# Optimization experiments

Measured on AMD Instinct MI355X. Metric: run time of the kernel, lower is better.

## Reference

```python
import math
import jax, jax.numpy as jnp
from jax import lax
import numpy as np

D_MODEL = 1024
BATCH = 16
SEQ = 256
DEPTH = 2
DEC_BATCH = 2
DEC_SEQ = 1024
PAST_LEN = 512

GRID_W = 64
HEAD_DIM = 64
MIX_A = D_MODEL // 2
MIX_B = D_MODEL // 4
MIX_C = D_MODEL - MIX_A - MIX_B
N_HEADS_A = MIX_A // (2 * HEAD_DIM)
KEY_DIM_B = HEAD_DIM
VAL_DIM_B = HEAD_DIM
N_HEADS_B = MIX_B // VAL_DIM_B
N_HEADS_C = MIX_C // HEAD_DIM
N_KV_C = N_HEADS_C // 2
GQA_GROUP = N_HEADS_C // N_KV_C
D_FF = 4 * D_MODEL
Q_BLOCK = 128
CHUNK = 64
ROPE_THETA = 10000.0
ROPE_AXIS_PAIRS = HEAD_DIM // 4
ALPHA = (2 * DEPTH) ** 0.25
BETA = (8 * DEPTH) ** -0.25
LN_EPS = 1e-6
RMS_EPS = 1e-6
F_MIN = 1e-6
PROJ_SIZES = (MIX_A, MIX_A, MIX_A,
              N_HEADS_B * KEY_DIM_B, N_HEADS_B * KEY_DIM_B,
              N_HEADS_B * KEY_DIM_B,
              N_HEADS_B * VAL_DIM_B, N_HEADS_B * VAL_DIM_B,
              MIX_C, N_KV_C * HEAD_DIM, N_KV_C * HEAD_DIM)
N_IN = sum(PROJ_SIZES)


def _layernorm(x, g, b):
    xf = x.astype(jnp.float32)
    mu = jnp.mean(xf, axis=-1, keepdims=True)
    var = jnp.mean(jnp.square(xf - mu), axis=-1, keepdims=True)
    return ((xf - mu) * lax.rsqrt(var + LN_EPS)).astype(x.dtype) * g + b


def _rmsnorm(x, g):
    xf = x.astype(jnp.float32)
    y = xf * lax.rsqrt(jnp.mean(jnp.square(xf), axis=-1, keepdims=True) + RMS_EPS)
    return y.astype(x.dtype) * g


def _axial_rope_tables(n_tokens):
    rows = n_tokens // GRID_W
    row = jnp.repeat(jnp.arange(rows, dtype=jnp.float32), GRID_W)
    col = (jnp.arange(rows * GRID_W) % GRID_W).astype(jnp.float32)
    inv = ROPE_THETA ** (-jnp.arange(ROPE_AXIS_PAIRS, dtype=jnp.float32) / ROPE_AXIS_PAIRS)
    ang = jnp.concatenate([row[:, None] * inv, col[:, None] * inv], axis=-1)
    return jnp.cos(ang), jnp.sin(ang)


def _apply_rope(x, cos, sin):
    shp = x.shape
    bshape = (1, cos.shape[0]) + (1,) * (x.ndim - 3) + (cos.shape[1],)
    c, s = cos.reshape(bshape), sin.reshape(bshape)
    xf = x.astype(jnp.float32).reshape(shp[:-1] + (HEAD_DIM // 2, 2))
    x1, x2 = xf[..., 0], xf[..., 1]
    out = jnp.stack([x1 * c - x2 * s, x1 * s + x2 * c], axis=-1)
    return out.reshape(shp).astype(x.dtype)


def _query_block_sweep(fn, q):
    B, T = q.shape[:2]
    nb = T // Q_BLOCK
    qb = jnp.moveaxis(q.reshape((B, nb, Q_BLOCK) + q.shape[2:]), 1, 0)
    out = jnp.moveaxis(lax.map(fn, qb), 0, 1)
    return out.reshape((B, T) + out.shape[3:])


def _diff_attn_block(qb, k, v, lam):
    s = jnp.einsum('bqhmd,bkhmd->bhmqk', qb, k).astype(jnp.float32) * HEAD_DIM ** -0.5
    p = jax.nn.softmax(s, axis=-1)
    w = p[:, :, 0] - lam * p[:, :, 1]
    return jnp.einsum('bhqk,bkhe->bqhe', w.astype(v.dtype), v)


def _gqa_block(qb, k, v):
    s = jnp.einsum('bqngd,bknd->bngqk', qb, k).astype(jnp.float32) * HEAD_DIM ** -0.5
    p = jax.nn.softmax(s, axis=-1).astype(v.dtype)
    return jnp.einsum('bngqk,bknd->bqngd', p, v)


def _log_forget(x, lb):
    lb = lb.astype(jnp.float32)
    f = lb + (1.0 - lb) * jax.nn.sigmoid(x.astype(jnp.float32))
    return jnp.log(jnp.maximum(f, F_MIN))


def _hgrn2_scan(q, k, v, g, s0):
    B, T, H, DK = q.shape
    DV = v.shape[-1]
    nc = T // CHUNK

    def chunks(a):
        a = a.astype(jnp.float32).reshape((B, nc, CHUNK) + a.shape[2:])
        return jnp.moveaxis(a, 1, 0)

    causal = jnp.tril(jnp.ones((CHUNK, CHUNK), dtype=bool))[None, :, :, None, None]

    def step(S, xs):
        qc, kc, vc, gc = xs
        b = jnp.cumsum(gc, axis=1)
        o_inter = jnp.einsum('bthk,bhkv->bthv', qc * jnp.exp(b), S)
        diff = b[:, :, None] - b[:, None, :]
        decay = jnp.where(causal, jnp.exp(jnp.where(causal, diff, 0.0)), 0.0)
        attn = jnp.einsum('bthk,bshk,btshk->bths', qc, kc, decay)
        o_intra = jnp.einsum('bths,bshv->bthv', attn, vc)
        b_end = b[:, -1]
        S = jnp.exp(b_end)[..., None] * S + jnp.einsum(
            'bshk,bshv->bhkv', kc * jnp.exp(b_end[:, None] - b), vc)
        return S, o_inter + o_intra

    s_fin, o = lax.scan(step, s0.astype(jnp.float32), (chunks(q), chunks(k), chunks(v), chunks(g)))
    return jnp.moveaxis(o, 0, 1).reshape(B, T, H, DV), s_fin


def _token_mixer(h, lp, li, rope, ctx):
    B, T, _ = h.shape
    z = h @ lp['w_in']
    qa, ka, va, qb, fb_f, fb_b, ib, gb, qc, kc, vc = jnp.split(
        z, np.cumsum(PROJ_SIZES)[:-1].tolist(), axis=-1)
    qa = qa.reshape(B, T, N_HEADS_A, 2, HEAD_DIM)
    ka = ka.reshape(B, T, N_HEADS_A, 2, HEAD_DIM)
    va = va.reshape(B, T, N_HEADS_A, 2 * HEAD_DIM)
    qc = _rmsnorm(qc.reshape(B, T, N_HEADS_C, HEAD_DIM), lp['qnorm_g'])
    kc = _rmsnorm(kc.reshape(B, T, N_KV_C, HEAD_DIM), lp['knorm_g'])
    vc = vc.reshape(B, T, N_KV_C, HEAD_DIM)
    if ctx is None:
        ka_all, va_all, kc_all, vc_all = ka, va, kc, vc
        s0_f = s0_b = jnp.zeros((B, N_HEADS_B, KEY_DIM_B, VAL_DIM_B), jnp.float32)
    else:
        cos, sin = rope
        qa = _apply_rope(qa, cos, sin)
        qc = _apply_rope(qc, cos, sin)
        ka_all = jnp.concatenate([_apply_rope(ka, cos, sin), ctx[0]], axis=1)
        va_all = jnp.concatenate([va, ctx[1]], axis=1)
        kc_all = jnp.concatenate([_apply_rope(kc, cos, sin), ctx[2]], axis=1)
        vc_all = jnp.concatenate([vc, ctx[3]], axis=1)
        s0_f, s0_b = ctx[4], ctx[5]

    lam_init = 0.8 - 0.6 * math.exp(-0.3 * li)
    lam = (jnp.exp(jnp.sum(lp['lam_q1'].astype(jnp.float32) * lp['lam_k1'].astype(jnp.float32)))
           - jnp.exp(jnp.sum(lp['lam_q2'].astype(jnp.float32) * lp['lam_k2'].astype(jnp.float32)))
           + lam_init)
    oa = _query_block_sweep(lambda q: _diff_attn_block(q, ka_all, va_all, lam), qa)
    oa = _rmsnorm(oa, lp['subln_g']) * (1.0 - lam_init)

    g_f = _log_forget(fb_f, lp['lb_fwd']).reshape(B, T, N_HEADS_B, KEY_DIM_B)
    g_b = _log_forget(fb_b, lp['lb_bwd']).reshape(B, T, N_HEADS_B, KEY_DIM_B)
    qb = jax.nn.silu(qb).reshape(B, T, N_HEADS_B, KEY_DIM_B)
    vb = ib.reshape(B, T, N_HEADS_B, VAL_DIM_B)
    flip = lambda a: jnp.flip(a, axis=1)
    o_f, s_f = _hgrn2_scan(qb, -jnp.expm1(g_f), vb, g_f, s0_f)
    o_b, s_b = _hgrn2_scan(flip(qb), -jnp.expm1(flip(g_b)), flip(vb), flip(g_b), s0_b)
    ob = (o_f + flip(o_b)).astype(h.dtype)
    ob = _rmsnorm(ob, lp['gnorm_g']) * jax.nn.silu(gb.reshape(B, T, N_HEADS_B, VAL_DIM_B))

    oc = _query_block_sweep(lambda q: _gqa_block(q, kc_all, vc_all),
                            qc.reshape(B, T, N_KV_C, GQA_GROUP, HEAD_DIM))

    mixed = jnp.concatenate([oa.reshape(B, T, MIX_A), ob.reshape(B, T, MIX_B),
                             oc.reshape(B, T, MIX_C)], axis=-1)
    own = (ka, va, kc, vc, s_f.astype(h.dtype), s_b.astype(h.dtype))
    return mixed @ lp['w_out'], own


def _layer(x, mod, lp, li, rope, ctx):
    sh1, sc1, g1, sh2, sc2, g2 = jnp.split(mod, 6, axis=-1)
    m, own = _token_mixer(x * (1.0 + sc1) + sh1, lp, li, rope, ctx)
    x = _layernorm(ALPHA * x + g1 * m, lp['ln1_g'], lp['ln1_b'])
    hid = jnp.square(jax.nn.relu((x * (1.0 + sc2) + sh2) @ lp['w_ff1']))
    x = _layernorm(ALPHA * x + g2 * (hid @ lp['w_ff2']), lp['ln2_g'], lp['ln2_b'])
    return x, own


def setup_inputs(seed: int = 0) -> dict:
    key = jax.random.key(seed)
    ks = jax.random.split(key, 32)
    f32 = jnp.float32
    nrm = lambda k, shape, s=1.0: s * jax.random.normal(k, shape, f32)
    return {
        'x_prompt': nrm(ks[0], (BATCH, SEQ, D_MODEL)),
        'x_sample': nrm(ks[1], (DEC_BATCH, DEC_SEQ, D_MODEL)),
        'cache_a_k': nrm(ks[2], (DEC_BATCH, DEPTH, PAST_LEN, N_HEADS_A, 2, HEAD_DIM)),
        'cache_a_v': nrm(ks[3], (DEC_BATCH, DEPTH, PAST_LEN, N_HEADS_A, 2 * HEAD_DIM)),
        'cache_c_k': nrm(ks[4], (DEC_BATCH, DEPTH, PAST_LEN, N_KV_C, HEAD_DIM)),
        'cache_c_v': nrm(ks[5], (DEC_BATCH, DEPTH, PAST_LEN, N_KV_C, HEAD_DIM)),
        'state_b_fwd': nrm(ks[6], (DEC_BATCH, DEPTH, N_HEADS_B, KEY_DIM_B, VAL_DIM_B)),
        'state_b_bwd': nrm(ks[7], (DEC_BATCH, DEPTH, N_HEADS_B, KEY_DIM_B, VAL_DIM_B)),
        'c': nrm(ks[8], (DEC_BATCH, D_MODEL)),
        'c_ctx': nrm(ks[9], (D_MODEL,)),
        'w_ada': nrm(ks[10], (DEPTH, D_MODEL, 6 * D_MODEL), 0.5 * D_MODEL ** -0.5),
        'b_ada': nrm(ks[11], (DEPTH, 6 * D_MODEL), 0.02),
        'w_in': nrm(ks[12], (DEPTH, D_MODEL, N_IN), D_MODEL ** -0.5),
        'w_out': nrm(ks[13], (DEPTH, MIX_A + MIX_B + MIX_C, D_MODEL), BETA * (MIX_A + MIX_B + MIX_C) ** -0.5),
        'lam_q1': nrm(ks[14], (DEPTH, HEAD_DIM), 0.1),
        'lam_k1': nrm(ks[15], (DEPTH, HEAD_DIM), 0.1),
        'lam_q2': nrm(ks[16], (DEPTH, HEAD_DIM), 0.1),
        'lam_k2': nrm(ks[17], (DEPTH, HEAD_DIM), 0.1),
        'subln_g': 1.0 + nrm(ks[18], (DEPTH, 2 * HEAD_DIM), 0.02),
        'lb_logits_fwd': nrm(ks[19], (DEPTH, N_HEADS_B * KEY_DIM_B), 0.5),
        'lb_logits_bwd': nrm(ks[20], (DEPTH, N_HEADS_B * KEY_DIM_B), 0.5),
        'gnorm_g': 1.0 + nrm(ks[21], (DEPTH, VAL_DIM_B), 0.02),
        'qnorm_g': 1.0 + nrm(ks[22], (DEPTH, HEAD_DIM), 0.02),
        'knorm_g': 1.0 + nrm(ks[23], (DEPTH, HEAD_DIM), 0.02),
        'ln1_g': 1.0 + nrm(ks[24], (DEPTH, D_MODEL), 0.02),
        'ln1_b': nrm(ks[25], (DEPTH, D_MODEL), 0.02),
        'ln2_g': 1.0 + nrm(ks[26], (DEPTH, D_MODEL), 0.02),
        'ln2_b': nrm(ks[27], (DEPTH, D_MODEL), 0.02),
        'w_ff1': nrm(ks[28], (DEPTH, D_MODEL, D_FF), D_MODEL ** -0.5),
        'w_ff2': nrm(ks[29], (DEPTH, D_FF, D_MODEL), BETA * D_FF ** -0.5),
    }


def reference(x_prompt, x_sample, cache_a_k, cache_a_v, cache_c_k, cache_c_v, state_b_fwd,
              state_b_bwd, c, c_ctx, w_ada, b_ada, w_in, w_out, lam_q1, lam_k1, lam_q2, lam_k2,
              subln_g, lb_logits_fwd, lb_logits_bwd, gnorm_g, qnorm_g, knorm_g, ln1_g, ln1_b,
              ln2_g, ln2_b, w_ff1, w_ff2):
    sm_f = jax.nn.softmax(lb_logits_fwd.astype(jnp.float32), axis=0)
    sm_b = jax.nn.softmax(lb_logits_bwd.astype(jnp.float32), axis=0)
# ... rest of the reference not shown
```

## Files before the change

kernel.hip:

```cpp
#include <hip/hip_runtime.h>
#include <hip/hip_cooperative_groups.h>
#include <stdint.h>
#include <stdio.h>
namespace cg = cooperative_groups;

#ifndef MULTI_LAUNCH
#define MULTI_LAUNCH 0
#endif

#define DI __device__ __forceinline__
typedef unsigned short u16;
using bf16x8 = __attribute__((ext_vector_type(8))) short;
using f32x4 = __attribute__((ext_vector_type(4))) float;
typedef __bf16 bf2_t __attribute__((ext_vector_type(2)));
typedef float f2_t __attribute__((ext_vector_type(2)));
typedef unsigned u32x4 __attribute__((ext_vector_type(4)));
typedef unsigned u32x2 __attribute__((ext_vector_type(2)));

constexpr int D = 1024, NTOK = 6144, NCTX = 4096, NIN = 3328, DFF = 4096;
constexpr float ALPHA = 1.41421356237309515f;
constexpr float LOG2E = 1.44269504088896341f;
constexpr int LDS_BYTES = 75776;
constexpr int NPHASE = 18;

constexpr size_t O_WTIN = 0;
constexpr size_t O_WTOUT = O_WTIN + (size_t)2 * NIN * D * 2;
constexpr size_t O_WTFF1 = O_WTOUT + (size_t)2 * D * D * 2;
constexpr size_t O_WTFF2 = O_WTFF1 + (size_t)2 * DFF * D * 2;
constexpr size_t O_MODS = O_WTFF2 + (size_t)2 * D * DFF * 2;
constexpr size_t O_ROPE = O_MODS + (size_t)2 * 3 * 6144 * 4;
constexpr size_t O_QA = O_ROPE + (size_t)1024 * 32 * 2 * 4;
constexpr size_t O_KACTX = O_QA + (size_t)NTOK * 512 * 2;
constexpr size_t O_KALAT = O_KACTX + (size_t)NCTX * 512 * 2;
constexpr size_t O_VTACTX = O_KALAT + (size_t)2 * 2 * 1536 * 512 * 2;
constexpr size_t O_VTALAT = O_VTACTX + (size_t)16 * 4 * 128 * 256 * 2;
constexpr size_t O_QC = O_VTALAT + (size_t)2 * 2 * 4 * 128 * 1536 * 2;
constexpr size_t O_KCCTX = O_QC + (size_t)NTOK * 256 * 2;
constexpr size_t O_KCLAT = O_KCCTX + (size_t)NCTX * 128 * 2;
constexpr size_t O_VTCCTX = O_KCLAT + (size_t)2 * 2 * 1536 * 128 * 2;
constexpr size_t O_VTCLAT = O_VTCCTX + (size_t)16 * 2 * 64 * 256 * 2;
constexpr size_t O_KV = O_VTCLAT + (size_t)2 * 2 * 2 * 64 * 1536 * 2;
constexpr size_t O_DEC = O_KV + (size_t)768 * 4096 * 4;
constexpr size_t O_MIXED = O_DEC + (size_t)768 * 64 * 4;
constexpr size_t O_XPRE1 = O_MIXED + (size_t)NTOK * 1024 * 2;
constexpr size_t O_ST1 = O_XPRE1 + (size_t)NTOK * 1024 * 4;
constexpr size_t O_XPRE2 = O_ST1 + (size_t)NTOK * 32 * 4;
constexpr size_t O_ST2 = O_XPRE2 + (size_t)NTOK * 1024 * 4;
constexpr size_t O_ABF = O_ST2 + (size_t)NTOK * 32 * 4;
constexpr size_t O_HQ = O_ABF + (size_t)NTOK * 1024 * 2;
constexpr size_t O_HGF = O_HQ + (size_t)NTOK * 256 * 4;
constexpr size_t O_HGB = O_HGF + (size_t)NTOK * 256 * 4;
constexpr size_t O_HI = O_HGB + (size_t)NTOK * 256 * 4;
constexpr size_t O_HSG = O_HI + (size_t)NTOK * 256 * 4;
constexpr size_t O_OI = O_HSG + (size_t)NTOK * 256 * 4;
constexpr size_t O_QE = O_OI + (size_t)2 * NTOK * 256 * 4;
constexpr size_t O_END1 = O_QE + (size_t)2 * NTOK * 256 * 4;
constexpr size_t O_HID = O_HQ;
constexpr size_t O_END2 = O_HID + (size_t)NTOK * 4096 * 2;
static_assert(O_END2 <= O_END1, "HID alias must fit");
static_assert(O_END1 <= (size_t)256 * 1024 * 1024, "workspace too big");

constexpr size_t OUT_YP = 0, OUT_YS = 4194304, OUT_AK = 6291456, OUT_AV = 10485760, OUT_CK = 14680064,
                 OUT_CV = 15728640, OUT_SF = 16777216, OUT_SB = 17301504;

struct P {
  const float* in[30];
  float* out;
  char* ws;
};

DI unsigned pack2(float a, float b) {
  f2_t v = {a, b};
  bf2_t r = __builtin_convertvector(v, bf2_t);
  return __builtin_bit_cast(unsigned, r);
}
DI u16 f2bf(float x) { return (u16)(pack2(x, 0.f) & 0xffffu); }
DI float ex2(float x) { return __builtin_amdgcn_exp2f(x); }
DI float siluf(float x) { return x / (1.f + expf(-x)); }
DI float shx(float v, int m) { return __shfl_xor(v, m, 64); }
DI float red16(float x) {
  x += __builtin_bit_cast(float, __builtin_amdgcn_update_dpp(0, __builtin_bit_cast(int, x), 0xB1, 0xF, 0xF, true));
  x += __builtin_bit_cast(float, __builtin_amdgcn_update_dpp(0, __builtin_bit_cast(int, x), 0x4E, 0xF, 0xF, true));
  x += __builtin_bit_cast(float, __builtin_amdgcn_update_dpp(0, __builtin_bit_cast(int, x), 0x141, 0xF, 0xF, true));
  x += __builtin_bit_cast(float, __builtin_amdgcn_update_dpp(0, __builtin_bit_cast(int, x), 0x140, 0xF, 0xF, true));
  return x;
}
DI float xor1(float x) { return __builtin_bit_cast(float, __builtin_amdgcn_update_dpp(0, __builtin_bit_cast(int, x), 0xB1, 0xF, 0xF, true)); }
DI int ltid() { int t = threadIdx.x; asm volatile("" : "+v"(t)); return t; }
#define MFMA16(a, b, c) __builtin_amdgcn_mfma_f32_16x16x32_bf16((a), (b), (c), 0, 0, 0)

DI void p0_mod(const P& p, int item, char* smem) {
  float* ssilu = (float*)smem;
  float* red = ssilu + 3072;
  const int tid = ltid();
  __syncthreads();
  for (int i = tid; i < 3072; i += 256) {
    int w = i >> 10, k = i & 1023;
    float v = (w == 0) ? p.in[9][k] : p.in[8][(w - 1) * 1024 + k];
    ssilu[i] = siluf(v);
  }
  __syncthreads();
  const int li = item / 96, j0 = (item % 96) * 64;
  const int c4 = tid & 15, kp = tid >> 4;
  const float* W = p.in[10] + (size_t)li * 1024 * 6144 + j0 + c4 * 4;
  float4 a0 = {0, 0, 0, 0}, a1 = a0, a2 = a0;
#pragma unroll 16
  for (int kk = 0; kk < 64; ++kk) {
    int k = kp * 64 + kk;
    float4 w4 = *(const float4*)(W + (size_t)k * 6144);
    float s0 = ssilu[k], s1 = ssilu[1024 + k], s2 = ssilu[2048 + k];
    a0.x += s0 * w4.x; a0.y += s0 * w4.y; a0.z += s0 * w4.z; a0.w += s0 * w4.w;
    a1.x += s1 * w4.x; a1.y += s1 * w4.y; a1.z += s1 * w4.z; a1.w += s1 * w4.w;
    a2.x += s2 * w4.x; a2.y += s2 * w4.y; a2.z += s2 * w4.z; a2.w += s2 * w4.w;
  }
  *(float4*)(red + (kp * 3 + 0) * 64 + c4 * 4) = a0;
  *(float4*)(red + (kp * 3 + 1) * 64 + c4 * 4) = a1;
  *(float4*)(red + (kp * 3 + 2) * 64 + c4 * 4) = a2;
  __syncthreads();
  if (tid < 192) {
    int w = tid >> 6, c = tid & 63;
    float s = p.in[11][li * 6144 + j0 + c];
    for (int q = 0; q < 16; ++q) s += red[(q * 3 + w) * 64 + c];
    ((float*)(p.ws + O_MODS))[(li * 3 + w) * 6144 + j0 + c] = s;
  }
}

DI void p0_rope(const P& p, int item) {
  float* R = (float*)(p.ws + O_ROPE);
  for (int i = ltid(); i < 4096; i += 256) {
    int idx = item * 4096 + i;
    int t = idx >> 5, pp = idx & 31;
    float inv = powf(10000.f, -(float)(pp & 15) / 16.f);
    float pos = (pp < 16) ? (float)(t >> 6) : (float)(t & 63);
    float ang = pos * inv;
    R[idx * 2] = cosf(ang);
    R[idx * 2 + 1] = sinf(ang);
  }
}

DI void p0_copyk(const P& p, int item, bool isA) {
  const int W = isA ? 512 : 128;
  const float* src = isA ? p.in[2] : p.in[4];
  u16* dst = (u16*)(p.ws + (isA ? O_KALAT : O_KCLAT));
  for (int i = 0; i < 4; ++i) {
    size_t e = (size_t)item * 4096 + (size_t)(ltid() + 256 * i) * 4;
    float4 v = *(const float4*)(src + e);
    int c = (int)(e % W);
    size_t r = e / W;
    int pp = (int)(r % 512);
    int bl = (int)(r / 512);
    int b = bl >> 1, li = bl & 1;
    uint2 o;
    o.x = pack2(v.x, v.y);
    o.y = pack2(v.z, v.w);
    *(uint2*)(dst + ((size_t)((li * 2 + b) * 1536 + 1024 + pp)) * W + c) = o;
  }
}

struct TDesc { const float* src; int sstride; u16* dst; int dstride; };

DI TDesc tdesc(const P& p, int t) {
  constexpr int T_IN = 1664, T_OUT = 512, T_FF1 = 2048, T_FF2 = 2048, T_AV = 256;
  TDesc d;
  if (t < T_IN) {
    int li = t / 832, r = t % 832, kt = r / 52, nt = r % 52;
    d.src = p.in[12] + (size_t)li * 1024 * NIN + (size_t)(kt * 64) * NIN + nt * 64; d.sstride = NIN;
    d.dst = (u16*)(p.ws + O_WTIN) + (size_t)li * NIN * 1024 + (size_t)(nt * 64) * 1024 + kt * 64; d.dstride = 1024;
  } else if ((t -= T_IN) < T_OUT) {
    int li = t / 256, r = t % 256, kt = r / 16, nt = r % 16;
    d.src = p.in[13] + (size_t)li * 1024 * 1024 + (size_t)(kt * 64) * 1024 + nt * 64; d.sstride = 1024;
    d.dst = (u16*)(p.ws + O_WTOUT) + (size_t)li * 1024 * 1024 + (size_t)(nt * 64) * 1024 + kt * 64; d.dstride = 1024;
  } else if ((t -= T_OUT) < T_FF1) {
    int li = t / 1024, r = t % 1024, kt = r / 64, nt = r % 64;
    d.src = p.in[28] + (size_t)li * 1024 * DFF + (size_t)(kt * 64) * DFF + nt * 64; d.sstride = DFF;
    d.dst = (u16*)(p.ws + O_WTFF1) + (size_t)li * DFF * 1024 + (size_t)(nt * 64) * 1024 + kt * 64; d.dstride = 1024;
  } else if ((t -= T_FF1) < T_FF2) {
    int li = t / 1024, r = t % 1024, kt = r / 16, nt = r % 16;
    d.src = p.in[29] + (size_t)li * DFF * 1024 + (size_t)(kt * 64) * 1024 + nt * 64; d.sstride = 1024;
    d.dst = (u16*)(p.ws + O_WTFF2) + (size_t)li * 1024 * DFF + (size_t)(nt * 64) * DFF + kt * 64; d.dstride = DFF;
  } else if ((t -= T_FF2) < T_AV) {
    int bl = t / 64, r = t % 64, pt = r / 8, ct = r % 8;
    int b = bl >> 1, li = bl & 1;
    d.src = p.in[3] + ((size_t)bl * 512 + pt * 64) * 512 + ct * 64; d.sstride = 512;
    d.dst = (u16*)(p.ws + O_VTALAT) + ((size_t)(li * 2 + b) * 512 + ct * 64) * 1536 + 1024 + pt * 64; d.dstride = 1536;
  } else {
    t -= T_AV;
    int bl = t / 16, r = t % 16, pt = r / 2, ct = r % 2;
    int b = bl >> 1, li = bl & 1;
    d.src = p.in[5] + ((size_t)bl * 512 + pt * 64) * 128 + ct * 64; d.sstride = 128;
    d.dst = (u16*)(p.ws + O_VTCLAT) + ((size_t)(li * 2 + b) * 128 + ct * 64) * 1536 + 1024 + pt * 64; d.dstride = 1536;
  }
  return d;
}

DI void phase0(const P& p, char* smem) {
  constexpr int N_MOD = 192, N_ROPE = 8, N_AK = 256, N_CK = 64;
  constexpr int B_ROPE = N_MOD, B_AK = B_ROPE + N_ROPE, B_CK = B_AK + N_AK, B_T = B_CK + N_CK;
  constexpr int NTILES = 1664 + 512 + 2048 + 2048 + 256 + 64;
  for (int it = blockIdx.x; it < B_T; it += gridDim.x) {
    if (it < B_ROPE) p0_mod(p, it, smem);
    else if (it < B_AK) p0_rope(p, it - B_ROPE);
    else if (it < B_CK) p0_copyk(p, it - B_AK, true);
    else p0_copyk(p, it - B_CK, false);
  }
  float* tl = (float*)smem;
  const int tid = ltid();
  const int lr = tid >> 4, lc4 = tid & 15;
  const int c = tid >> 2, rs = tid & 3;
  int t = blockIdx.x;
  f32x4 v[4];
  TDesc cur;
  if (t < NTILES) {
    cur = tdesc(p, t);
#pragma unroll
    for (int i = 0; i < 4; ++i) v[i] = *(const f32x4*)(cur.src + (size_t)(lr + 16 * i) * cur.sstride + lc4 * 4);
  }
  while (t < NTILES) {
    __syncthreads();
#pragma unroll
    for (int i = 0; i < 4; ++i) {
      float* q = tl + (lr + 16 * i) * 65 + lc4 * 4;
      q[0] = v[i].x; q[1] = v[i].y; q[2] = v[i].z; q[3] = v[i].w;
    }
    const int tn = t + gridDim.x;
    TDesc nxt = cur;
    if (tn < NTILES) {
      nxt = tdesc(p, tn);
#pragma unroll
      for (int i = 0; i < 4; ++i) v[i] = *(const f32x4*)(nxt.src + (size_t)(lr + 16 * i) * nxt.sstride + lc4 * 4);
    }
    __syncthreads();
    u32x4 o0, o1;
    {
      const float* q = tl + (rs * 16) * 65 + c;
      o0.x = pack2(q[0 * 65], q[1 * 65]);   o0.y = pack2(q[2 * 65], q[3 * 65]);
      o0.z = pack2(q[4 * 65], q[5 * 65]);   o0.w = pack2(q[6 * 65], q[7 * 65]);
      o1.x = pack2(q[8 * 65], q[9 * 65]);   o1.y = pack2(q[10 * 65], q[11 * 65]);
      o1.z = pack2(q[12 * 65], q[13 * 65]); o1.w = pack2(q[14 * 65], q[15 * 65]);
    }
    u32x4* dp = (u32x4*)(cur.dst + (size_t)c * cur.dstride + rs * 16);
    dp[0] = o0;
    dp[1] = o1;
    cur = nxt;
    t = tn;
  }
}

struct GA {
  const float* alo;
  const float* ahi;
  const float* stats;
  const float* lng;
  const float* lnb;
  const float* mods;
  int sc_off, sh_off;
  const u16* a16;
  const u16* bt;
  int K, N;
  float* xout;
  float* sout;
  u16* hid;
};

DI void epi_inproj(const P& p, int li, f32x4 (&acc)[4][4], int R0, int C0);


template <int EPI>
DI void gemm_tile(const P& p, const GA& g, int li, int m0, int n0, char* smem) {
  const int tid = ltid(), lane = tid & 63, wid = tid >> 6, wr = wid >> 1, wc = wid & 1;
  const int l16 = lane & 15, q4 = lane >> 4;
  u16* sA0 = (u16*)smem;
  u16* sB0 = sA0 + 128 * 72;
  u16* sA1 = sB0 + 128 * 72;
  u16* sB1 = sA1 + 128 * 72;
  float2* sStat = (float2*)(smem + 73728);
  const int K = g.K;
  const int rtype = (m0 < NCTX) ? 0 : 1 + ((m0 - NCTX) >> 10);
  const float* modv = g.mods + rtype * 6144;
  const float* fsrc = (m0 < NCTX) ? g.alo + (size_t)m0 * 1024 : g.ahi + (size_t)(m0 - NCTX) * 1024;

  __syncthreads();
  if constexpr (EPI == 1) {
    if (g.stats != nullptr && tid < 128) {
      const float4* sp = (const float4*)(g.stats + (size_t)(m0 + tid) * 32);
      float s1 = 0.f, s2 = 0.f;
#pragma unroll
      for (int i = 0; i < 8; ++i) {
        float4 v = sp[i];
        s1 += v.x + v.z;
        s2 += v.y + v.w;
      }
      float mu = s1 * (1.f / 1024.f);
      float var = s2 * (1.f / 1024.f) - mu * mu;
      sStat[tid] = make_float2(mu, rsqrtf(fmaxf(var, 0.f) + 1e-6f));
    }
  }

  f32x4 acc[4][4];
#pragma unroll
  for (int i = 0; i < 4; ++i)
#pragma unroll
    for (int j = 0; j < 4; ++j) acc[i][j] = f32x4{0.f, 0.f, 0.f, 0.f};

  u32x4 ra0[4], rb0[4], ra1[4], rb1[4];
  const unsigned goff = (unsigned)(tid >> 3) * (unsigned)K + (unsigned)(tid & 7) * 8u;
  const unsigned loff = (unsigned)(tid >> 3) * 72u + (unsigned)(tid & 7) * 8u;
  const u16* abase = g.a16 + (size_t)m0 * K;
  const u16* bbase = g.bt + (size_t)n0 * K;
#define GLOAD(RA, RB, KT)                                                        \
  _Pragma("unroll") for (int i = 0; i < 4; ++i) {                                \
    RA[i] = *(const u32x4*)(abase + (size_t)(32 * i) * K + (KT) * 64 + goff);    \
    RB[i] = *(const u32x4*)(bbase + (size_t)(32 * i) * K + (KT) * 64 + goff);    \
  }
#define LSTORE(SA, SB, RA, RB)                                                   \
  _Pragma("unroll") for (int i = 0; i < 4; ++i) {                                \
    *(u32x4*)(SA + 32 * i * 72 + loff) = RA[i];                                  \
    *(u32x4*)(SB + 32 * i * 72 + loff) = RB[i];                                  \
  }
#define COMPUTE(SA, SB)                                                          \
  _Pragma("unroll") for (int s = 0; s < 2; ++s) {                                \
    bf16x8 af[4], bfr[4];                                                        \
    _Pragma("unroll") for (int i = 0; i < 4; ++i) {                              \
      af[i] = *(const bf16x8*)(SA + (wr * 64 + i * 16 + l16) * 72 + s * 32 + q4 * 8);  \
      bfr[i] = *(const bf16x8*)(SB + (wc * 64 + i * 16 + l16) * 72 + s * 32 + q4 * 8); \
    }                                                                            \
    _Pragma("unroll") for (int i = 0; i < 4; ++i)                                \
      _Pragma("unroll") for (int j = 0; j < 4; ++j) acc[i][j] = MFMA16(af[i], bfr[j], acc[i][j]); \
    __builtin_amdgcn_sched_barrier(0);                                           \
  }

  const int nk = K >> 6;
#define SB0 __builtin_amdgcn_sched_barrier(0)
  GLOAD(ra0, rb0, 0);
  SB0;
  GLOAD(ra1, rb1, 1);
  SB0;
  LSTORE(sA0, sB0, ra0, rb0);
  SB0;
  GLOAD(ra0, rb0, 2);
  SB0;
  __syncthreads();
#pragma unroll 1
  for (int kt = 0; kt < nk - 4; kt += 2) {
    SB0;
    LSTORE(sA1, sB1, ra1, rb1);
    SB0;
    GLOAD(ra1, rb1, kt + 3);
    SB0;
    COMPUTE(sA0, sB0);
    __syncthreads();
    SB0;
    LSTORE(sA0, sB0, ra0, rb0);
    SB0;
    GLOAD(ra0, rb0, kt + 4);
    SB0;
    COMPUTE(sA1, sB1);
    __syncthreads();
  }
  SB0;
  LSTORE(sA1, sB1, ra1, rb1);
  SB0;
  GLOAD(ra1, rb1, nk - 1);
  SB0;
  COMPUTE(sA0, sB0);
  __syncthreads();
  SB0;
  LSTORE(sA0, sB0, ra0, rb0);
  SB0;
  COMPUTE(sA1, sB1);
  __syncthreads();
  SB0;
  LSTORE(sA1, sB1, ra1, rb1);
  SB0;
  COMPUTE(sA0, sB0);
  __syncthreads();
  SB0;
  COMPUTE(sA1, sB1);
#undef GLOAD
#undef LSTORE
#undef COMPUTE
#undef SB0
  asm volatile("" ::: "memory");

  const int R0 = m0 + wr * 64, C0 = n0 + wc * 64;
  if constexpr (EPI == 0) {
    epi_inproj(p, li, acc, R0, C0);
  } else if constexpr (EPI == 1) {
    float gate[4], lg[4], lb[4];
#pragma unroll
    for (int j = 0; j < 4; ++j) {
      int col = C0 + j * 16 + l16;
      gate[j] = modv[g.sc_off + col];
      lg[j] = g.stats ? g.lng[col] : 1.f;
      lb[j] = g.stats ? g.lnb[col] : 0.f;
    }
#pragma unroll
    for (int i = 0; i < 4; ++i) {
#pragma unroll
      for (int r = 0; r < 4; ++r) {
        int lrow = wr * 64 + i * 16 + q4 * 4 + r;
        float mu = 0.f, rs = 1.f;
        if (g.stats != nullptr) {
          float2 st = sStat[lrow];
          mu = st.x;
          rs = st.y;
        }
        float s1 = 0.f, s2 = 0.f;
#pragma unroll
        for (int j = 0; j < 4; ++j) {
          int col = C0 + j * 16 + l16;
          float x = fsrc[(size_t)lrow * 1024 + col];
          x = (x - mu) * rs * lg[j] + lb[j];
          float v = ALPHA * x + gate[j] * acc[i][j][r];
          g.xout[(size_t)(m0 + lrow) * 1024 + col] = v;
          s1 += v;
          s2 += v * v;
        }
        s1 = red16(s1);
        s2 = red16(s2);
        if (l16 == 0) *(float2*)(g.sout + (size_t)(m0 + lrow) * 32 + (C0 >> 6) * 2) = make_float2(s1, s2);
      }
    }
  } else {
    float* sC = (float*)smem;
    __syncthreads();
#pragma unroll
    for (int i = 0; i < 4; ++i)
#pragma unroll
      for (int j = 0; j < 4; ++j)
#pragma unroll
        for (int r = 0; r < 4; ++r) sC[(wr * 64 + i * 16 + q4 * 4 + r) * 132 + wc * 64 + j * 16 + l16] = acc[i][j][r];
    __syncthreads();
    if constexpr (EPI == 1) {
      const int hl = lane & 31, rsel = lane >> 5;
      const int col = n0 + hl * 4;
      const f32x4 gate4 = *(const f32x4*)(modv + g.sc_off + col);
      f32x4 lg4 = {1.f, 1.f, 1.f, 1.f}, lb4 = {0.f, 0.f, 0.f, 0.f};
      if (g.stats != nullptr) {
        lg4 = *(const f32x4*)(g.lng + col);
        lb4 = *(const f32x4*)(g.lnb + col);
      }
#pragma unroll 4
      for (int pp = 0; pp < 16; ++pp) {
        const int lrow = pp * 8 + wid * 2 + rsel;
        f32x4 a = *(const f32x4*)(sC + lrow * 132 + hl * 4);
        f32x4 x = *(const f32x4*)(fsrc + (size_t)lrow * 1024 + col);
        float mu = 0.f, rs = 1.f;
        if (g.stats != nullptr) {
          float2 st = sStat[lrow];
          mu = st.x;
          rs = st.y;
        }
        x = (x - mu) * rs * lg4 + lb4;
        f32x4 v = ALPHA * x + gate4 * a;
        *(f32x4*)(g.xout + (size_t)(m0 + lrow) * 1024 + col) = v;
        float s1 = (v.x + v.y) + (v.z + v.w);
        float s2 = (v.x * v.x + v.y * v.y) + (v.z * v.z + v.w * v.w);
        s1 = red16(s1);
        s2 = red16(s2);
        if ((lane & 15) == 0) *(float2*)(g.sout + (size_t)(m0 + lrow) * 32 + ((n0 >> 6) + (hl >> 4)) * 2) = make_float2(s1, s2);
      }
    } else {
#pragma unroll
      for (int pp = 0; pp < 8; ++pp) {
        const int idx = tid + 256 * pp;
        const int lrow = idx >> 4, c8 = idx & 15;
        f32x4 a0 = *(const f32x4*)(sC + lrow * 132 + c8 * 8);
        f32x4 a1 = *(const f32x4*)(sC + lrow * 132 + c8 * 8 + 4);
        a0.x = fmaxf(a0.x, 0.f); a0.y = fmaxf(a0.y, 0.f); a0.z = fmaxf(a0.z, 0.f); a0.w = fmaxf(a0.w, 0.f);
        a1.x = fmaxf(a1.x, 0.f); a1.y = fmaxf(a1.y, 0.f); a1.z = fmaxf(a1.z, 0.f); a1.w = fmaxf(a1.w, 0.f);
        u32x4 o;
        o.x = pack2(a0.x * a0.x, a0.y * a0.y);
        o.y = pack2(a0.z * a0.z, a0.w * a0.w);
        o.z = pack2(a1.x * a1.x, a1.y * a1.y);
        o.w = pack2(a1.z * a1.z, a1.w * a1.w);
        *(u32x4*)(g.hid + (size_t)(m0 + lrow) * DFF + n0 + c8 * 8) = o;
      }
    }
  }
}

DI void epi_inproj(const P& p, int li, f32x4 (&acc)[4][4], int R0, int C0) {
  const int lane = ltid() & 63, l16 = lane & 15, q4 = lane >> 4;
  const int seg = C0 >> 6;
  const bool lat = R0 >= NCTX;
  const float2* rope = (const float2*)(p.ws + O_ROPE);
  int b, tb;
  if (!lat) { b = R0 >> 8; tb = R0 & 255; } else { b = (R0 - NCTX) >> 10; tb = (R0 - NCTX) & 1023; }

  enum { T_QA, T_KA, T_VA, T_QB, T_FF, T_FB, T_IB, T_GB, T_QC, T_KC, T_VC };
  int type, cbase;
  if (seg < 8) { type = T_QA; cbase = seg * 64; }
  else if (seg < 16) { type = T_KA; cbase = (seg - 8) * 64; }
  else if (seg < 24) { type = T_VA; cbase = (seg - 16) * 64; }
  else if (seg < 28) { type = T_QB; cbase = (seg - 24) * 64; }
  else if (seg < 32) { type = T_FF; cbase = (seg - 28) * 64; }
  else if (seg < 36) { type = T_FB; cbase = (seg - 32) * 64; }
  else if (seg < 40) { type = T_IB; cbase = (seg - 36) * 64; }
  else if (seg < 44) { type = T_GB; cbase = (seg - 40) * 64; }
  else if (seg < 48) { type = T_QC; cbase = (seg - 44) * 64; }
  else if (seg < 50) { type = T_KC; cbase = (seg - 48) * 64; }
  else { type = T_VC; cbase = (seg - 50) * 64; }

  if (type == T_QC || type == T_KC) {
    const float* gv = (type == T_QC ? p.in[22] : p.in[23]) + li * 64;
    float gj[4];
#pragma unroll
    for (int j = 0; j < 4; ++j) gj[j] = gv[j * 16 + l16];
#pragma unroll
    for (int i = 0; i < 4; ++i)
#pragma unroll
      for (int r = 0; r < 4; ++r) {
        float ss = 0.f;
#pragma unroll
        for (int j = 0; j < 4; ++j) ss += acc[i][j][r] * acc[i][j][r];
        ss = red16(ss);
        float rs = rsqrtf(ss * (1.f / 64.f) + 1e-6f);
#pragma unroll
        for (int j = 0; j < 4; ++j) acc[i][j][r] = acc[i][j][r] * rs * gj[j];
      }
  }
  if (!lat && (type == T_KA || type == T_VA || type == T_KC || type == T_VC)) {
    float* o;
    int W;
    if (type == T_KA) { o = p.out + OUT_AK; W = 512; }
    else if (type == T_VA) { o = p.out + OUT_AV; W = 512; }
    else if (type == T_KC) { o = p.out + OUT_CK; W = 128; }
    else { o = p.out + OUT_CV; W = 128; }
#pragma unroll
    for (int i = 0; i < 4; ++i)
#pragma unroll
      for (int r = 0; r < 4; ++r) {
        int t = tb + i * 16 + q4 * 4 + r;
        size_t base = ((size_t)(b * 2 + li) * 256 + t) * W + cbase;
#pragma unroll
        for (int j = 0; j < 4; ++j) o[base + j * 16 + l16] = acc[i][j][r];
      }
  }
  if (lat && (type == T_QA || type == T_KA || type == T_QC || type == T_KC)) {
#pragma unroll
    for (int i = 0; i < 4; ++i)
#pragma unroll
      for (int r = 0; r < 4; ++r) {
        int t = tb + i * 16 + q4 * 4 + r;
#pragma unroll
        for (int j = 0; j < 4; ++j) {
          float v = acc[i][j][r];
          float pv = xor1(v);
          float2 cs = rope[t * 32 + j * 8 + (l16 >> 1)];
          acc[i][j][r] = (l16 & 1) ? (pv * cs.y + v * cs.x) : (v * cs.x - pv * cs.y);
        }
      }
  }

  if (type == T_QA || type == T_KA || type == T_QC || type == T_KC) {
    u16* dst;
    int W;
    size_t rowbase;
    if (type == T_QA) { dst = (u16*)(p.ws + O_QA); W = 512; rowbase = (size_t)R0 * 512; }
    else if (type == T_QC) { dst = (u16*)(p.ws + O_QC); W = 256; rowbase = (size_t)R0 * 256; }
    else if (type == T_KA) {
      W = 512;
      if (!lat) { dst = (u16*)(p.ws + O_KACTX); rowbase = (size_t)R0 * 512; }
      else { dst = (u16*)(p.ws + O_KALAT); rowbase = ((size_t)(li * 2 + b) * 1536 + tb) * 512; }
    } else {
      W = 128;
      if (!lat) { dst = (u16*)(p.ws + O_KCCTX); rowbase = (size_t)R0 * 128; }
      else { dst = (u16*)(p.ws + O_KCLAT); rowbase = ((size_t)(li * 2 + b) * 1536 + tb) * 128; }
    }
#pragma unroll
    for (int i = 0; i < 4; ++i)
#pragma unroll
      for (int r = 0; r < 4; ++r) {
        size_t base = rowbase + (size_t)(i * 16 + q4 * 4 + r) * W + cbase;
#pragma unroll
        for (int j = 0; j < 4; ++j) dst[base + j * 16 + l16] = f2bf(acc[i][j][r]);
      }
  } else if (type == T_VA || type == T_VC) {
    u16* dst;
    int L;
    size_t hb;
    if (type == T_VA) {
      int h = cbase >> 7, dv0 = cbase & 127;
      if (!lat) { dst = (u16*)(p.ws + O_VTACTX); L = 256; hb = ((size_t)(b * 4 + h) * 128 + dv0) * 256; }
      else { dst = (u16*)(p.ws + O_VTALAT); L = 1536; hb = ((size_t)((li * 2 + b) * 4 + h) * 128 + dv0) * 1536; }
    } else {
      int n = cbase >> 6;
      if (!lat) { dst = (u16*)(p.ws + O_VTCCTX); L = 256; hb = ((size_t)(b * 2 + n) * 64) * 256; }
      else { dst = (u16*)(p.ws + O_VTCLAT); L = 1536; hb = ((size_t)((li * 2 + b) * 2 + n) * 64) * 1536; }
    }
#pragma unroll
    for (int i = 0; i < 4; ++i)
#pragma unroll
      for (int j = 0; j < 4; ++j) {
        uint2 o;
        o.x = pack2(acc[i][j][0], acc[i][j][1]);
        o.y = pack2(acc[i][j][2], acc[i][j][3]);
        *(uint2*)(dst + hb + (size_t)(j * 16 + l16) * L + tb + i * 16 + q4 * 4) = o;
      }
  } else {
    float* dst;
    if (type == T_QB) dst = (float*)(p.ws + O_HQ);
    else if (type == T_FF) dst = (float*)(p.ws + O_HGF);
    else if (type == T_FB) dst = (float*)(p.ws + O_HGB);
    else if (type == T_IB) dst = (float*)(p.ws + O_HI);
    else dst = (float*)(p.ws + O_HSG);
    float lbv[4] = {0.f, 0.f, 0.f, 0.f};
    if ((type == T_FF || type == T_FB) && li == 1) {
      const float* lg = (type == T_FF) ? p.in[19] : p.in[20];
#pragma unroll
      for (int j = 0; j < 4; ++j) {
        int c = cbase + j * 16 + l16;
        lbv[j] = 1.f / (1.f + expf(lg[c] - lg[256 + c]));
      }
    }
#pragma unroll
    for (int i = 0; i < 4; ++i)
#pragma unroll
      for (int r = 0; r < 4; ++r) {
        size_t base = (size_t)(R0 + i * 16 + q4 * 4 + r) * 256 + cbase;
#pragma unroll
        for (int j = 0; j < 4; ++j) {
          float v = acc[i][j][r];
          float o;
          if (type == T_QB || type == T_GB) o = v * __frcp_rn(1.f + __expf(-v));
          else if (type == T_IB) o = v;
          else {
            float sg = __frcp_rn(1.f + __expf(-v));
            float f = lbv[j] + (1.f - lbv[j]) * sg;
            o = __logf(fmaxf(f, 1e-6f));
          }
          dst[base + j * 16 + l16] = o;
        }
      }
  }
}

template <int EPI>
DI void gemm_phase(const P& p, const GA& g, int li, char* smem) {
  const int NT = g.N >> 7;
  const int xcd = blockIdx.x & 7, lb = blockIdx.x >> 3, nlb = gridDim.x >> 3;
  if (lb >= nlb) return;
  for (int t = lb; t < 6 * NT; t += nlb) {
    int mt = xcd * 6 + t % 6, nt = t / 6;
    gemm_tile<EPI>(p, g, li, mt * 128, nt * 128, smem);
  }
}


template <int KW, int DV>
DI void attn_gload(const u16* Kb, int kstride, const u16* VT, int L, int kb, int tid, u32x4 (&kr)[KW / 32], u32x4 (&vr)[DV / 32]) {
  constexpr int KPR = 256 / (KW / 8);
  const unsigned koff = (unsigned)(tid / (KW / 8)) * (unsigned)kstride + (unsigned)(tid % (KW / 8)) * 8u;
  const unsigned voff = (unsigned)(tid >> 3) * (unsigned)L + (unsigned)(tid & 7) * 8u;
#pragma unroll
  for (int i = 0; i < KW / 32; ++i) {
    const u16* kbp = Kb + (size_t)(kb * 64 + KPR * i) * kstride;
    kr[i] = *(const u32x4*)(kbp + koff);
  }
#pragma unroll
  for (int i = 0; i < DV / 32; ++i) {
    const u16* vbp = VT + (size_t)(32 * i) * L + kb * 64;
    vr[i] = *(const u32x4*)(vbp + voff);
  }
}
template <int KW, int DV>
DI void attn_lstore(u16* sK, u16* sV, int tid, const u32x4 (&kr)[KW / 32], const u32x4 (&vr)[DV / 32]) {
  constexpr int KS = KW + 8;
#pragma unroll
  for (int i = 0; i < KW / 32; ++i) {
    int idx = tid + 256 * i;
    int key = idx / (KW / 8), cc = idx % (KW / 8);
    *(u32x4*)(sK + key * KS + cc * 8) = kr[i];
  }
#pragma unroll
  for (int i = 0; i < DV / 32; ++i) {
    int idx = tid + 256 * i;
    int row = idx >> 3, cc = idx & 7;
    *(u32x4*)(sV + row * 72 + cc * 8) = vr[i];
  }
}

template <int KW, int DV>
DI void attn_compute(const u16* sK, const u16* sV, int kfo, int l16, int q4, const bf16x8& qf0, const bf16x8& qf1,
                     f32x4 (&o)[DV / 16], float& m, float& l) {
  constexpr int KS = KW + 8, NDT = DV / 16;
  const float c = 0.125f * LOG2E;
  f32x4 st[4];
#pragma unroll
  for (int kt = 0; kt < 4; ++kt) {
    const u16* kp = sK + (kt * 16 + l16) * KS + kfo + q4 * 8;
    bf16x8 k0 = *(const bf16x8*)kp;
    bf16x8 k1 = *(const bf16x8*)(kp + 32);
    f32x4 z = {0.f, 0.f, 0.f, 0.f};
    z = MFMA16(k0, qf0, z);
    st[kt] = MFMA16(k1, qf1, z);
  }
  float bm = st[0][0];
#pragma unroll
  for (int kt = 0; kt < 4; ++kt)
#pragma unroll
    for (int r = 0; r < 4; ++r) bm = fmaxf(bm, st[kt][r]);
  bm = fmaxf(bm, shx(bm, 16));
  bm = fmaxf(bm, shx(bm, 32));
  const float mn = fmaxf(m, bm);
  const float alpha = ex2((m - mn) * c);
  m = mn;
  float ps = 0.f;
#pragma unroll
  for (int kt = 0; kt < 4; ++kt)
#pragma unroll
    for (int r = 0; r < 4; ++r) {
      float pv = ex2((st[kt][r] - mn) * c);
      st[kt][r] = pv;
      ps += pv;
    }
  l = l * alpha + ps;
#pragma unroll
  for (int d = 0; d < NDT; ++d) {
    o[d][0] *= alpha; o[d][1] *= alpha; o[d][2] *= alpha; o[d][3] *= alpha;
  }
#pragma unroll
  for (int ks = 0; ks < 2; ++ks) {
    u32x4 pu;
    pu.x = pack2(st[2 * ks][0], st[2 * ks][1]);
    pu.y = pack2(st[2 * ks][2], st[2 * ks][3]);
    pu.z = pack2(st[2 * ks + 1][0], st[2 * ks + 1][1]);
    pu.w = pack2(st[2 * ks + 1][2], st[2 * ks + 1][3]);
    bf16x8 pf = __builtin_bit_cast(bf16x8, pu);
#pragma unroll
    for (int d = 0; d < NDT; ++d) {
      const u16* vp = sV + (d * 16 + l16) * 72 + ks * 32 + q4 * 4;
      u32x2 v0 = *(const u32x2*)vp;
      u32x2 v1 = *(const u32x2*)(vp + 16);
      u32x4 vu = {v0.x, v0.y, v1.x, v1.y};
      bf16x8 vf = __builtin_bit_cast(bf16x8, vu);
      o[d] = MFMA16(vf, pf, o[d]);
    }
  }
}

template <int KW, int DV, bool DIFF>
DI void attn_item(const u16* Q, int qstride, int qcol, int qrow0, const u16* Kb, int kstride, const u16* VT, int L,
                          int nkeys, u16* mixed, int mixcol, float lam, float postscale, const float* subg, char* smem) {
  const int tid = ltid(), lane = tid & 63, wid = tid >> 6, l16 = lane & 15, q4 = lane >> 4;
  const int qsub = wid & 1, var = wid >> 1;
  constexpr int KS = KW + 8;
  constexpr int STAGE = 64 * KS + DV * 72;
  u16* sK0 = (u16*)smem;
  u16* sV0 = sK0 + 64 * KS;
  u16* sK1 = sK0 + STAGE;
  u16* sV1 = sV0 + STAGE;
  constexpr int KPT = KW / 32, VPT = DV / 32, NDT = DV / 16;
  const int kfo = DIFF ? var * 64 : 0;

  const u16* qp = Q + (size_t)(qrow0 + qsub * 16 + l16) * qstride + qcol + var * 64 + q4 * 8;
  const bf16x8 qf0 = *(const bf16x8*)qp;
  const bf16x8 qf1 = *(const bf16x8*)(qp + 32);

  u32x4 kr0[KPT], vr0[VPT], kr1[KPT], vr1[VPT];
  f32x4 o[NDT];
#pragma unroll
  for (int d = 0; d < NDT; ++d) o[d] = f32x4{0.f, 0.f, 0.f, 0.f};
  float m = -INFINITY, l = 0.f;
  const int nkb = nkeys >> 6;
#define SB0 __builtin_amdgcn_sched_barrier(0)
  attn_gload<KW, DV>(Kb, kstride, VT, L, 0, tid, kr0, vr0);
  SB0;
  attn_gload<KW, DV>(Kb, kstride, VT, L, 1, tid, kr1, vr1);
  SB0;
  __syncthreads();
  attn_lstore<KW, DV>(sK0, sV0, tid, kr0, vr0);
  SB0;
  attn_gload<KW, DV>(Kb, kstride, VT, L, 2, tid, kr0, vr0);
  SB0;
  __syncthreads();
#pragma unroll 1
  for (int kb = 0; kb < nkb - 4; kb += 2) {
    SB0;
    attn_lstore<KW, DV>(sK1, sV1, tid, kr1, vr1);
    SB0;
    attn_gload<KW, DV>(Kb, kstride, VT, L, kb + 3, tid, kr1, vr1);
    SB0;
    attn_compute<KW, DV>(sK0, sV0, kfo, l16, q4, qf0, qf1, o, m, l);
    __syncthreads();
    SB0;
    attn_lstore<KW, DV>(sK0, sV0, tid, kr0, vr0);
    SB0;
    attn_gload<KW, DV>(Kb, kstride, VT, L, kb + 4, tid, kr0, vr0);
    SB0;
    attn_compute<KW, DV>(sK1, sV1, kfo, l16, q4, qf0, qf1, o, m, l);
    __syncthreads();
  }
  SB0;
  attn_lstore<KW, DV>(sK1, sV1, tid, kr1, vr1);
  SB0;
  attn_gload<KW, DV>(Kb, kstride, VT, L, nkb - 1, tid, kr1, vr1);
  SB0;
  attn_compute<KW, DV>(sK0, sV0, kfo, l16, q4, qf0, qf1, o, m, l);
  __syncthreads();
  SB0;
  attn_lstore<KW, DV>(sK0, sV0, tid, kr0, vr0);
  SB0;
  attn_compute<KW, DV>(sK1, sV1, kfo, l16, q4, qf0, qf1, o, m, l);
  __syncthreads();
  SB0;
  attn_lstore<KW, DV>(sK1, sV1, tid, kr1, vr1);
  SB0;
  attn_compute<KW, DV>(sK0, sV0, kfo, l16, q4, qf0, qf1, o, m, l);
  __syncthreads();
  SB0;
  attn_compute<KW, DV>(sK1, sV1, kfo, l16, q4, qf0, qf1, o, m, l);
  __syncthreads();
#undef SB0
  l += shx(l, 16);
  l += shx(l, 32);
  const float inv = 1.f / l;
  const int row = qrow0 + qsub * 16 + l16;
  if constexpr (DIFF) {
    __syncthreads();
    float* sO = (float*)smem;
    if (var == 1) {
#pragma unroll
      for (int d = 0; d < NDT; ++d)
        *(float4*)(sO + (qsub * 16 + l16) * 132 + d * 16 + q4 * 4) =
            make_float4(o[d][0] * inv, o[d][1] * inv, o[d][2] * inv, o[d][3] * inv);
    }
    __syncthreads();
    if (var == 0) {
      float ss = 0.f;
#pragma unroll
      for (int d = 0; d < NDT; ++d) {
        float4 o1 = *(const float4*)(sO + (qsub * 16 + l16) * 132 + d * 16 + q4 * 4);
        o[d][0] = o[d][0] * inv - lam * o1.x;
        o[d][1] = o[d][1] * inv - lam * o1.y;
        o[d][2] = o[d][2] * inv - lam * o1.z;
        o[d][3] = o[d][3] * inv - lam * o1.w;
        ss += o[d][0] * o[d][0] + o[d][1] * o[d][1] + o[d][2] * o[d][2] + o[d][3] * o[d][3];
      }
      ss += shx(ss, 16);
      ss += shx(ss, 32);
      const float rs = rsqrtf(ss * (1.f / 128.f) + 1e-6f) * postscale;
#pragma unroll
      for (int d = 0; d < NDT; ++d) {
        float4 gg = *(const float4*)(subg + d * 16 + q4 * 4);
        uint2 ov;
        ov.x = pack2(o[d][0] * rs * gg.x, o[d][1] * rs * gg.y);
        ov.y = pack2(o[d][2] * rs * gg.z, o[d][3] * rs * gg.w);
        *(uint2*)(mixed + (size_t)row * 1024 + mixcol + d * 16 + q4 * 4) = ov;
      }
    }
  } else {
#pragma unroll
    for (int d = 0; d < NDT; ++d) {
      uint2 ov;
      ov.x = pack2(o[d][0] * inv, o[d][1] * inv);
      ov.y = pack2(o[d][2] * inv, o[d][3] * inv);
      *(uint2*)(mixed + (size_t)row * 1024 + mixcol + var * 64 + d * 16 + q4 * 4) = ov;
    }
  }
}

DI void attnA_item(const P& p, int li, int it, char* smem) {
  const int lane = ltid() & 63;
  float d1 = p.in[14][li * 64 + lane] * p.in[15][li * 64 + lane];
  float d2 = p.in[16][li * 64 + lane] * p.in[17][li * 64 + lane];
#pragma unroll
  for (int s = 1; s < 64; s <<= 1) { d1 += shx(d1, s); d2 += shx(d2, s); }
  const float lam_init = 0.8f - 0.6f * expf(-0.3f * (float)li);
  const float lam = expf(d1) - expf(d2) + lam_init;
  const u16* QA = (const u16*)(p.ws + O_QA);
  u16* mixed = (u16*)(p.ws + O_MIXED);
  const float* subg = p.in[18] + li * 128;
  int qrow0, L;
  const u16 *Kb, *VT;
  int h;
  if (it < 256) {
    int b = it >> 7, qb = it & 31;
    h = (it >> 5) & 3;
    Kb = (const u16*)(p.ws + O_KALAT) + (size_t)(li * 2 + b) * 1536 * 512 + h * 128;
    VT = (const u16*)(p.ws + O_VTALAT) + (size_t)((li * 2 + b) * 4 + h) * 128 * 1536;
    qrow0 = NCTX + b * 1024 + qb * 32;
    L = 1536;
  } else {
    it -= 256;
    int b = it >> 5, qb = it & 7;
    h = (it >> 3) & 3;
    Kb = (const u16*)(p.ws + O_KACTX) + (size_t)b * 256 * 512 + h * 128;
    VT = (const u16*)(p.ws + O_VTACTX) + (size_t)(b * 4 + h) * 128 * 256;
    qrow0 = b * 256 + qb * 32;
    L = 256;
  }
  attn_item<128, 128, true>(QA, 512, h * 128, qrow0, Kb, 512, VT, L, L, mixed, h * 128, lam, 1.f - lam_init, subg, smem);
}
DI void attnC_item(const P& p, int li, int it, char* smem) {
  const u16* QC = (const u16*)(p.ws + O_QC);
  u16* mixed = (u16*)(p.ws + O_MIXED);
  int qrow0, L, n;
  const u16 *Kb, *VT;
  if (it < 128) {
    int b = it >> 6, qb = it & 31;
    n = (it >> 5) & 1;
    Kb = (const u16*)(p.ws + O_KCLAT) + (size_t)(li * 2 + b) * 1536 * 128 + n * 64;
    VT = (const u16*)(p.ws + O_VTCLAT) + (size_t)((li * 2 + b) * 2 + n) * 64 * 1536;
    qrow0 = NCTX + b * 1024 + qb * 32;
    L = 1536;
  } else {
    it -= 128;
    int b = it >> 4, qb = it & 7;
    n = (it >> 3) & 1;
    Kb = (const u16*)(p.ws + O_KCCTX) + (size_t)b * 256 * 128 + n * 64;
    VT = (const u16*)(p.ws + O_VTCCTX) + (size_t)(b * 2 + n) * 64 * 256;
    qrow0 = b * 256 + qb * 32;
    L = 256;
  }
  attn_item<64, 64, false>(QC, 256, n * 128, qrow0, Kb, 128, VT, L, L, mixed, 768 + n * 128, 0.f, 1.f, nullptr, smem);
}

DI void h1_item(const P& p, int item, char* smem) {
  const int tid = ltid(), lane = tid & 63, w = tid >> 6, l16 = lane & 15, q4 = lane >> 4;
  const int dir = item & 1, h = (item >> 1) & 3, tc = item >> 3;
  const int row0 = tc * 64;
  float* sQ = (float*)smem;
  float* sB = sQ + 64 * 68;
  float* sK = sB + 64 * 68;
  u16* sVT = (u16*)(sK + 64 * 68);
  float* sTot = (float*)(sVT + 64 * 72);
  const float* HQ = (const float*)(p.ws + O_HQ);
  const float* HG = (const float*)(p.ws + (dir ? O_HGB : O_HGF));
  const float* HI = (const float*)(p.ws + O_HI);
  float* OI = (float*)(p.ws + O_OI) + (size_t)dir * NTOK * 256;
  u16* QE = (u16*)(p.ws + O_QE) + (size_t)dir * NTOK * 256;
  float* KV = (float*)(p.ws + O_KV) + (size_t)item * 4096;
  float* DEC = (float*)(p.ws + O_DEC) + (size_t)item * 64;

  __syncthreads();
#pragma unroll
  for (int i = 0; i < 4; ++i) {
    int idx = tid + 256 * i;
    int lo = idx >> 4, c4 = idx & 15;
    int row = dir ? row0 + 63 - lo : row0 + lo;
    size_t off = (size_t)row * 256 + h * 64 + c4 * 4;
    *(float4*)(sQ + lo * 68 + c4 * 4) = *(const float4*)(HQ + off);
    *(float4*)(sB + lo * 68 + c4 * 4) = *(const float4*)(HG + off);
    float4 v = *(const float4*)(HI + off);
    sVT[(c4 * 4 + 0) * 72 + lo] = f2bf(v.x);
    sVT[(c4 * 4 + 1) * 72 + lo] = f2bf(v.y);
    sVT[(c4 * 4 + 2) * 72 + lo] = f2bf(v.z);
// ... 513 lines not shown
```

Before: 965.9 us.

## Prefetch next GEMM tile's first K-slices during current tile's tail

```diff
diff --git a/kernel.hip b/kernel.hip
--- a/kernel.hip
+++ b/kernel.hip
@@ -266,7 +266,8 @@
 
 
 template <int EPI>
-DI void gemm_tile(const P& p, const GA& g, int li, int m0, int n0, char* smem) {
+DI void gemm_tile(const P& p, const GA& g, int li, int m0, int n0, char* smem, u32x4 (&ra0)[4], u32x4 (&rb0)[4],
+                  u32x4 (&ra1)[4], u32x4 (&rb1)[4], bool primed, int nm0, int nn0) {
   const int tid = ltid(), lane = tid & 63, wid = tid >> 6, wr = wid >> 1, wc = wid & 1;
   const int l16 = lane & 15, q4 = lane >> 4;
   u16* sA0 = (u16*)smem;
@@ -279,6 +280,23 @@
   const float* modv = g.mods + rtype * 6144;
   const float* fsrc = (m0 < NCTX) ? g.alo + (size_t)m0 * 1024 : g.ahi + (size_t)(m0 - NCTX) * 1024;
 
+  if (!primed) {
+    const unsigned goff_ = (unsigned)(tid >> 3) * (unsigned)g.K + (unsigned)(tid & 7) * 8u;
+    const u16* ab_ = g.a16 + (size_t)m0 * g.K;
+    const u16* bb_ = g.bt + (size_t)n0 * g.K;
+#pragma unroll
+    for (int i = 0; i < 4; ++i) {
+      ra0[i] = *(const u32x4*)(ab_ + (size_t)(32 * i) * g.K + goff_);
+      rb0[i] = *(const u32x4*)(bb_ + (size_t)(32 * i) * g.K + goff_);
+    }
+    __builtin_amdgcn_sched_barrier(0);
+#pragma unroll
+    for (int i = 0; i < 4; ++i) {
+      ra1[i] = *(const u32x4*)(ab_ + (size_t)(32 * i) * g.K + 64 + goff_);
+      rb1[i] = *(const u32x4*)(bb_ + (size_t)(32 * i) * g.K + 64 + goff_);
+    }
+    __builtin_amdgcn_sched_barrier(0);
+  }
   __syncthreads();
   if constexpr (EPI == 1) {
     if (g.stats != nullptr && tid < 128) {
@@ -302,7 +320,6 @@
 #pragma unroll
     for (int j = 0; j < 4; ++j) acc[i][j] = f32x4{0.f, 0.f, 0.f, 0.f};
 
-  u32x4 ra0[4], rb0[4], ra1[4], rb1[4];
   const unsigned goff = (unsigned)(tid >> 3) * (unsigned)K + (unsigned)(tid & 7) * 8u;
   const unsigned loff = (unsigned)(tid >> 3) * 72u + (unsigned)(tid & 7) * 8u;
   const u16* abase = g.a16 + (size_t)m0 * K;
@@ -331,10 +348,6 @@
 
   const int nk = K >> 6;
 #define SB0 __builtin_amdgcn_sched_barrier(0)
-  GLOAD(ra0, rb0, 0);
-  SB0;
-  GLOAD(ra1, rb1, 1);
-  SB0;
   LSTORE(sA0, sB0, ra0, rb0);
   SB0;
   GLOAD(ra0, rb0, 2);
@@ -364,13 +377,25 @@
   SB0;
   COMPUTE(sA0, sB0);
   __syncthreads();
+  const u16* nabase = g.a16 + (size_t)nm0 * K;
+  const u16* nbbase = g.bt + (size_t)nn0 * K;
   SB0;
   LSTORE(sA0, sB0, ra0, rb0);
   SB0;
+  _Pragma("unroll") for (int i = 0; i < 4; ++i) {
+    ra0[i] = *(const u32x4*)(nabase + (size_t)(32 * i) * K + goff);
+    rb0[i] = *(const u32x4*)(nbbase + (size_t)(32 * i) * K + goff);
+  }
+  SB0;
   COMPUTE(sA1, sB1);
   __syncthreads();
   SB0;
   LSTORE(sA1, sB1, ra1, rb1);
+  SB0;
+  _Pragma("unroll") for (int i = 0; i < 4; ++i) {
+    ra1[i] = *(const u32x4*)(nabase + (size_t)(32 * i) * K + 64 + goff);
+    rb1[i] = *(const u32x4*)(nbbase + (size_t)(32 * i) * K + 64 + goff);
+  }
   SB0;
   COMPUTE(sA0, sB0);
   __syncthreads();
@@ -641,9 +666,14 @@
   const int NT = g.N >> 7;
   const int xcd = blockIdx.x & 7, lb = blockIdx.x >> 3, nlb = gridDim.x >> 3;
   if (lb >= nlb) return;
+  u32x4 ra0[4], rb0[4], ra1[4], rb1[4];
+  bool primed = false;
   for (int t = lb; t < 6 * NT; t += nlb) {
     int mt = xcd * 6 + t % 6, nt = t / 6;
-    gemm_tile<EPI>(p, g, li, mt * 128, nt * 128, smem);
+    const int tn = (t + nlb < 6 * NT) ? t + nlb : t;
+    const int nmt = xcd * 6 + tn % 6, nnt = tn / 6;
+    gemm_tile<EPI>(p, g, li, mt * 128, nt * 128, smem, ra0, rb0, ra1, rb1, primed, nmt * 128, nnt * 128);
+    primed = true;
   }
 }
 
```

New measurement: 965.2 us. No clear change (-0.1%).
